# Kernel tuning notes

Hardware: AMD Instinct MI355X
Metric: run time of the kernel (lower is better)

Reference implementation:

```python
import math
import jax, jax.numpy as jnp
from jax import lax

D_MODEL = 1024
BATCH = 2
SEQ = 16384
DEPTH = 2
DEC_BATCH = 16
DEC_SEQ = 2048

HEAD_DIM = 64
N_EVEN = (DEPTH + 1) // 2
N_ODD = DEPTH // 2
DA_HEADS = 4
DA_VDIM = 2 * HEAD_DIM
DA_QK = DA_HEADS * 2 * HEAD_DIM
DA_V = DA_HEADS * DA_VDIM
HY_CH = D_MODEL // 2
HY_ORDER = 2
HY_BANDS = 8
HY_EMB = 1 + 2 * HY_BANDS
HY_HIDDEN = 64
HY_FAST_DECAY = 0.3
HY_SLOW_DECAY = 1.5
HY_TARGET = 1e-2
EVEN_IN = 2 * DA_QK + DA_V + 3 * HY_CH
EVEN_OUT = DA_V + HY_CH
NA_HEADS = 8
GRID_W = 64
NA_ROWS_MAX = 8
NA_COLS = 16
NA_W = NA_HEADS * HEAD_DIM
WG_HEADS = 8
WG_KV_HEADS = 2
WG_WINDOW = 128
WG_BLOCK = 128
WG_Q = WG_HEADS * HEAD_DIM
WG_KV = WG_KV_HEADS * HEAD_DIM
ODD_IN = 3 * NA_W + WG_Q + 2 * WG_KV
ODD_OUT = NA_W + WG_Q
T5_BUCKETS = 32
T5_MAX_DIST = 128
T5_HEADS = 8
N_MEM = 256
MEM_HEADS = 4
MEM_W = MEM_HEADS * HEAD_DIM
D_FF = 4 * D_MODEL
Q_BLOCK = 128
EPS = 1e-6
NEG_INF = -1e30


def rms_f32(x, g):
    xf = x.astype(jnp.float32)
    return xf * lax.rsqrt(jnp.mean(xf * xf, axis=-1, keepdims=True) + EPS) * g.astype(jnp.float32)


def rmsnorm(x, g):
    return rms_f32(x, g).astype(x.dtype)


def t5_bucket(rel):
    half = T5_BUCKETS // 2
    exact = half // 2
    n = jnp.abs(rel)
    nf = jnp.maximum(n, 1).astype(jnp.float32)
    large = exact + (jnp.log(nf / exact) / math.log(T5_MAX_DIST / exact) * (half - exact)).astype(jnp.int32)
    large = jnp.minimum(large, half - 1)
    return jnp.where(rel > 0, half, 0) + jnp.where(n < exact, n, large)


def lambda_init(layer):
    return 0.8 - 0.6 * math.exp(-0.3 * layer)


def diff_attention(q, k, v, lam, q_gain, k_gain, sub_gain, t5_table, lam_init):
    B, L = q.shape[:2]
    nb = L // Q_BLOCK
    q = rms_f32(q, q_gain) * (HEAD_DIM ** -0.5)
    k = rms_f32(k, k_gain)
    v = v.astype(jnp.float32)
    lf = lam.astype(jnp.float32)
    lam_val = jnp.exp(jnp.sum(lf[0] * lf[1])) - jnp.exp(jnp.sum(lf[2] * lf[3])) + lam_init
    qb = jnp.moveaxis(q.reshape(B, nb, Q_BLOCK, DA_HEADS, 2, HEAD_DIM), 1, 0)
    kpos = jnp.arange(L, dtype=jnp.int32)
    table = t5_table.astype(jnp.float32)

    def block(args):
        i, qi = args
        qpos = i * Q_BLOCK + jnp.arange(Q_BLOCK, dtype=jnp.int32)
        bias = table[t5_bucket(kpos[None, :] - qpos[:, None])]
        bias = jnp.transpose(bias, (2, 0, 1)).reshape(DA_HEADS, 2, Q_BLOCK, L)
        s = jnp.einsum('bqhmd,bkhmd->bhmqk', qi, k) + bias[None]
        p = jax.nn.softmax(s, axis=-1)
        a = p[:, :, 0] - lam_val * p[:, :, 1]
        return jnp.einsum('bhqk,bkhd->bqhd', a, v)

    o = lax.map(block, (jnp.arange(nb, dtype=jnp.int32), qb))
    o = jnp.moveaxis(o, 0, 1).reshape(B, L, DA_HEADS, DA_VDIM)
    o = rms_f32(o, sub_gain) * (1.0 - lam_init)
    return o.reshape(B, L, DA_V)


def hyena_filters(L, w1, b1, freq, w2, b2, w3):
    t_idx = jnp.arange(L, dtype=jnp.float32)
    t01 = t_idx / max(L - 1, 1)
    w = 2.0 * math.pi * t_idx / L
    f = jnp.linspace(1e-4, HY_BANDS - 1, HY_BANDS, dtype=jnp.float32)
    ang = w[:, None] * f[None, :]
    z = jnp.concatenate([t01[:, None], jnp.cos(ang), -jnp.sin(ang)], axis=-1)
    fr = freq.astype(jnp.float32)
    h = jnp.sin(fr[0] * (z @ w1.astype(jnp.float32) + b1.astype(jnp.float32)))
    h = jnp.sin(fr[1] * (h @ w2.astype(jnp.float32) + b2.astype(jnp.float32)))
    h = (h @ w3.astype(jnp.float32)).reshape(L, HY_ORDER, 2, HY_CH)
    min_decay = math.log(HY_TARGET) / HY_SLOW_DECAY
    max_decay = math.log(HY_TARGET) / HY_FAST_DECAY
    deltas = jnp.abs(jnp.linspace(min_decay, max_decay, HY_CH, dtype=jnp.float32))
    h = h * jnp.exp(-t01[:, None] * deltas[None, :])[:, None, None, :]
    fwd, bwd = h[:, :, 0], h[:, :, 1]
    k2 = jnp.concatenate([fwd, jnp.zeros((1, HY_ORDER, HY_CH), jnp.float32), bwd[1:][::-1]], axis=0)
    k2 = k2 / jnp.sum(jnp.abs(k2), axis=0, keepdims=True)
    return jnp.fft.rfft(k2, n=2 * L, axis=0)


def hyena_mixer(u, conv_w, conv_b, skip, kf):
    L = u.shape[1]
    up = jnp.pad(u, ((0, 0), (1, 1), (0, 0)))
    uc = up[:, :-2] * conv_w[0] + up[:, 1:-1] * conv_w[1] + up[:, 2:] * conv_w[2] + conv_b
    v, x1, x2 = jnp.split(uc.astype(jnp.float32), 3, axis=-1)
    sk = skip.astype(jnp.float32)
    z = v
    for o, gate in enumerate((x1, x2)):
        zc = jnp.fft.irfft(jnp.fft.rfft(z, n=2 * L, axis=1) * kf[:, o][None], n=2 * L, axis=1)[:, :L]
        z = gate * (zc + sk[o] * z)
    return z


def neighbourhood_attention(q, k, v, q_gain, k_gain, rpb):
    B, L = q.shape[:2]
    rows = L // GRID_W
    kr = min(NA_ROWS_MAX, rows)
    q = rms_f32(q, q_gain) * (HEAD_DIM ** -0.5)
    k = rms_f32(k, k_gain).reshape(B, rows, GRID_W, NA_HEADS, HEAD_DIM)
    v = v.astype(jnp.float32).reshape(B, rows, GRID_W, NA_HEADS, HEAD_DIM)
    qr = jnp.moveaxis(q.reshape(B, rows, GRID_W, NA_HEADS, HEAD_DIM), 1, 0)
    cols = jnp.arange(GRID_W, dtype=jnp.int32)
    c_start = jnp.clip(cols - NA_COLS // 2, 0, GRID_W - NA_COLS)
    idx_c = c_start[:, None] + jnp.arange(NA_COLS, dtype=jnp.int32)[None, :]
    dc = idx_c - cols[:, None] + (NA_COLS - 1)
    rpb_f = rpb.astype(jnp.float32)

    def row(args):
        r, qi = args
        r_start = jnp.clip(r - kr // 2, 0, rows - kr)
        kg = lax.dynamic_slice_in_dim(k, r_start, kr, axis=1)[:, :, idx_c]
        vg = lax.dynamic_slice_in_dim(v, r_start, kr, axis=1)[:, :, idx_c]
        dr = r_start + jnp.arange(kr, dtype=jnp.int32) - r + (NA_ROWS_MAX - 1)
        bias = rpb_f[:, dr[None, :, None], dc[:, None, :]]
        s = jnp.einsum('bchd,bicjhd->bhcij', qi, kg) + bias[None]
        p = jax.nn.softmax(s.reshape(B, NA_HEADS, GRID_W, kr * NA_COLS), axis=-1).reshape(s.shape)
        return jnp.einsum('bhcij,bicjhd->bchd', p, vg)

    o = lax.map(row, (jnp.arange(rows, dtype=jnp.int32), qr))
    return jnp.moveaxis(o, 0, 1).reshape(B, L, NA_W)


def window_gqa(q, k, v, q_gain, k_gain, sink, t5_table):
    B, L = q.shape[:2]
    nb = L // WG_BLOCK
    grp = WG_HEADS // WG_KV_HEADS
    q = (rms_f32(q, q_gain) * (HEAD_DIM ** -0.5)).reshape(B, nb, WG_BLOCK, WG_KV_HEADS, grp, HEAD_DIM)
    k = rms_f32(k, k_gain)
    v = v.astype(jnp.float32)

    def band(t):
        tp = jnp.pad(t, ((0, 0), (WG_BLOCK, WG_BLOCK), (0, 0), (0, 0)))
        tp = tp.reshape(B, nb + 2, WG_BLOCK, WG_KV_HEADS, HEAD_DIM)
        return jnp.concatenate([tp[:, :-2], tp[:, 1:-1], tp[:, 2:]], axis=2)

    kb, vb = band(k), band(v)
    qi = jnp.arange(WG_BLOCK, dtype=jnp.int32)
    ki = jnp.arange(3 * WG_BLOCK, dtype=jnp.int32)
    rel = ki[None, :] - WG_BLOCK - qi[:, None]
    bias = t5_table.astype(jnp.float32)[t5_bucket(rel)]
    bias = jnp.transpose(bias, (2, 0, 1)).reshape(WG_KV_HEADS, grp, WG_BLOCK, 3 * WG_BLOCK)
    kpos = jnp.arange(nb, dtype=jnp.int32)[:, None] * WG_BLOCK - WG_BLOCK + ki[None, :]
    valid = (jnp.abs(rel) <= WG_WINDOW)[None] & ((kpos >= 0) & (kpos < L))[:, None, :]
    s = jnp.einsum('bnqgrd,bnkgd->bngrqk', q, kb) + bias[None, None]
    s = jnp.where(valid[None, :, None, None], s, NEG_INF)
    sink_l = jnp.broadcast_to(sink.astype(jnp.float32).reshape(WG_KV_HEADS, grp, 1, 1), s.shape[:-1] + (1,))
    p = jax.nn.softmax(jnp.concatenate([s, sink_l], axis=-1), axis=-1)[..., :-1]
    o = jnp.einsum('bngrqk,bnkgd->bnqgrd', p, vb)
    return o.reshape(B, L, WG_Q)


def memory_attention(x, mem, norm_g, mem_norm_g, wq, wkv, wo, qg, kg):
    B, L, _ = x.shape
    M = mem.shape[1]
    h = rmsnorm(x, norm_g)
    m = rmsnorm(mem, mem_norm_g)
    q = rms_f32((h @ wq).reshape(B, L, MEM_HEADS, HEAD_DIM), qg) * (HEAD_DIM ** -0.5)
    kv = (m @ wkv).reshape(B, M, 2, MEM_HEADS, HEAD_DIM)
    k = rms_f32(kv[:, :, 0], kg)
    v = kv[:, :, 1].astype(jnp.float32)
    p = jax.nn.softmax(jnp.einsum('blhd,bmhd->bhlm', q, k), axis=-1)
    o = jnp.einsum('bhlm,bmhd->blhd', p, v).reshape(B, L, MEM_W)
    return o.astype(x.dtype) @ wo


def sq_relu_mlp(x, g, w1, w2):
    h = rmsnorm(x, g) @ w1
    return jnp.square(jax.nn.relu(h)) @ w2


def trunk(x, mem, t5_table, norm_mix, norm_mem, norm_memkv, norm_mlp,
          w_in_even, da_q_gain, da_k_gain, da_lambda, da_sub_gain,
          hy_conv_w, hy_conv_b, hy_w1, hy_b1, hy_freq, hy_w2, hy_b2, hy_w3, hy_skip, w_out_even,
          w_in_odd, na_q_gain, na_k_gain, na_rpb, wg_q_gain, wg_k_gain, wg_sink, w_out_odd,
          mem_wq, mem_wkv, mem_wo, mem_q_gain, mem_k_gain, mlp_w1, mlp_w2):
    B, L, _ = x.shape
    for layer in range(DEPTH):
        h = rmsnorm(x, norm_mix[layer])
        if layer % 2 == 0:
            j = layer // 2
            proj = h @ w_in_even[j]
            qa, ka, va, ub = jnp.split(proj, [DA_QK, 2 * DA_QK, 2 * DA_QK + DA_V], axis=-1)
            oa = diff_attention(qa.reshape(B, L, DA_HEADS, 2, HEAD_DIM),
                                ka.reshape(B, L, DA_HEADS, 2, HEAD_DIM),
                                va.reshape(B, L, DA_HEADS, DA_VDIM),
                                da_lambda[j], da_q_gain[j], da_k_gain[j], da_sub_gain[j],
                                t5_table, lambda_init(layer))
            kf = hyena_filters(L, hy_w1[j], hy_b1[j], hy_freq[j], hy_w2[j], hy_b2[j], hy_w3[j])
            ob = hyena_mixer(ub, hy_conv_w[j], hy_conv_b[j], hy_skip[j], kf)
            mix = jnp.concatenate([oa, ob], axis=-1).astype(x.dtype) @ w_out_even[j]
        else:
            j = layer // 2
            proj = h @ w_in_odd[j]
            qc, kc, vc, qd, kd, vd = jnp.split(
                proj, [NA_W, 2 * NA_W, 3 * NA_W, 3 * NA_W + WG_Q, 3 * NA_W + WG_Q + WG_KV], axis=-1)
            oc = neighbourhood_attention(qc.reshape(B, L, NA_HEADS, HEAD_DIM),
# ... rest of the reference not shown
```

## Files before the change

kernel.hip:

```cpp
#include <hip/hip_runtime.h>
#include <hip/hip_cooperative_groups.h>
#include <cstdio>
namespace cg = cooperative_groups;

#define DI __device__ __forceinline__
#define PROBE 0
typedef unsigned short bf16_t;
using bf16x8 = __attribute__((ext_vector_type(8))) short;
using s16x4 = __attribute__((ext_vector_type(4))) short;
using f32x4 = __attribute__((ext_vector_type(4))) float;
#define MFMA16(a, b, c) __builtin_amdgcn_mfma_f32_16x16x32_bf16((a), (b), (c), 0, 0, 0)

constexpr int NTHR = 512;
constexpr int T_ALL = 65536;
constexpr int T_P = 32768;
constexpr int LP = 16384, LS = 2048;
constexpr int DM = 1024;
constexpr float EPS = 1e-6f;
constexpr float LOG2E = 1.4426950408889634f;
constexpr float QSCALE = 0.125f * 1.4426950408889634f;
constexpr int SMEM_BYTES = 144 * 1024;
constexpr size_t MiB = (size_t)1 << 20;

constexpr size_t WS_XB = 0;
// ... 442 lines not shown
      S8_BAR; S8_WAIT_L(0); S8_MMA(1, 0, At, B0); S8_BAR; S8_SCHED;
      S8_STAGE(S8_SB(0, 1), b2 + hstepB, voffB);
      S8_WAIT_V(6); S8_BAR; S8_MMA(1, 1, At, B1); S8_BAR;
      S8_LDB(B0, 1, 0); S8_SCHED; S8_LDA(At, 1, 0); S8_STAGE(S8_SA(0, 1), a2 + hstepA, voffA);
      S8_WAIT_L(8); S8_BAR; S8_WAIT_L(0); S8_MMA(0, 0, At, B0); S8_BAR; S8_SCHED;
      S8_LDB(B1, 1, 1); S8_STAGE(S8_SB(1, 0), b3, voffB);
      S8_BAR; S8_WAIT_L(0); S8_MMA(0, 1, At, B1); S8_BAR;
      S8_LDA(At, 1, 1); S8_STAGE(S8_SA(1, 0), a3, voffA);
      S8_BAR; S8_WAIT_L(0); S8_MMA(1, 0, At, B0); S8_BAR; S8_SCHED;
      S8_STAGE(S8_SB(1, 1), b3 + hstepB, voffB);
      S8_WAIT_V(6); S8_BAR; S8_MMA(1, 1, At, B1); S8_BAR;
    }
#ifndef S8_NOEPI
    { const int lane2 = opaque((int)__builtin_amdgcn_mbcnt_hi(~0u, __builtin_amdgcn_mbcnt_lo(~0u, 0u))); s8_epilogue<NAT>(acc, seg, cur.m0, wr, lane2 & 15, lane2 >> 4); }
#else
    if (seg.type == 77) *(f32x4*)(seg.xout + fr) = acc[0][0][0][0] + acc[1][1][3][1] + acc[0][1][2][0] + acc[1][0][1][1];
#endif
    if (!has_next) break;
#pragma unroll
    for (int a = 0; a < 2; ++a)
#pragma unroll
      for (int b = 0; b < 2; ++b)
#pragma unroll
        for (int m = 0; m < 4; ++m)
#pragma unroll
          for (int n = 0; n < 2; ++n) acc[a][b][m][n] = (f32x4){0.f, 0.f, 0.f, 0.f};
    cur = nxt; ++ui;
    seg = segfn(cur, wc);
  }
  S8_WAIT_V(0);
  if (wr == 0) S8_BAR;
  S8_BAR;
}

enum { AM_MEM = 0, AM_DIFF = 1, AM_WG = 2, AM_NA = 3 };
constexpr int ATT_LUT_OFS = 73728;
constexpr int ATT_O0_OFS = 77824;

template <int VD, int MODE>
DI void attn_core(char* smem, const bf16_t* Q, int ldq, const bf16_t* K, int ldk, const bf16_t* Vt, int ldv,
                  int qpos0, int kbeg, int kend, int nrows, float sink_l2, float (&O)[2][VD / 16][4]) {
  constexpr int NDB = VD / 16;
  constexpr int STAGE = 8192 + VD * 128;
  constexpr int NL = 1 + VD / 64;
  extern __shared__ __attribute__((aligned(16))) char shm[];
  const int tid = opaque((int)threadIdx.x), lane = tid & 63, wave = tid >> 6;
  const int l16 = lane & 15, g = lane >> 4;
  const float* lut = (const float*)(smem + ATT_LUT_OFS);
  bf16x8 qf[2][2];
#pragma unroll
  for (int qb = 0; qb < 2; ++qb)
#pragma unroll
    for (int kk = 0; kk < 2; ++kk) qf[qb][kk] = *(const bf16x8*)(Q + (size_t)(32 * wave + 16 * qb + l16) * ldq + 32 * kk + 8 * g);
  float m[2] = {-1e30f, -1e30f}, l[2] = {0.f, 0.f};
#pragma unroll
  for (int qb = 0; qb < 2; ++qb)
#pragma unroll
    for (int db = 0; db < NDB; ++db)
#pragma unroll
      for (int r = 0; r < 4; ++r) O[qb][db][r] = 0.f;
  const int wq0 = qpos0 + 32 * wave;
  const int srow = 8 * wave + (lane >> 3);
  const int schunk = (lane & 7) ^ (lane >> 3);
#define ATT_ISSUE(k0_, st_) do { \
    __builtin_amdgcn_global_load_lds((const unsigned*)(K + (size_t)((k0_) + srow) * ldk + 8 * schunk), (__attribute__((address_space(3))) unsigned*)(shm + (st_) * STAGE + wave * 1024), 16, 0, 0); \
    __builtin_amdgcn_global_load_lds((const unsigned*)(Vt + (size_t)(srow) * ldv + (k0_) + 8 * schunk), (__attribute__((address_space(3))) unsigned*)(shm + (st_) * STAGE + 8192 + wave * 1024), 16, 0, 0); \
    if (VD == 128) __builtin_amdgcn_global_load_lds((const unsigned*)(Vt + (size_t)(srow + 64) * ldv + (k0_) + 8 * schunk), (__attribute__((address_space(3))) unsigned*)(shm + (st_) * STAGE + 8192 + 8192 + wave * 1024), 16, 0, 0); } while (0)
  const int ntile = (kend - kbeg) >> 6;
  ATT_ISSUE(kbeg, 0);
  if (ntile > 1) { ATT_ISSUE(kbeg + 64, 1); asm volatile("s_waitcnt vmcnt(%0)" :: "n"(NL) : "memory"); }
  else asm volatile("s_waitcnt vmcnt(0)" ::: "memory");
  __builtin_amdgcn_s_barrier();
  int it = 0, st = 0;
  for (int k0 = kbeg; k0 < kend; k0 += 64, ++it) {
    { const int st2 = (st >= 1) ? st - 1 : 2; if (it + 2 < ntile) ATT_ISSUE(k0 + 128, st2); }
    const char* Ks = shm + st * STAGE; const char* Vs = Ks + 8192;
    bool active = true;
    if (MODE == AM_WG) active = !(k0 + 63 < wq0 - 128 || k0 > wq0 + 31 + 128);
    int na_rs = 0; const int qr = wq0 >> 6, kr = k0 >> 6;
    if (MODE == AM_NA) { na_rs = min(max(qr - 4, 0), nrows - 8); active = (kr >= na_rs && kr < na_rs + 8); }
    if (active) {
      f32x4 S[2][4];
#pragma unroll
      for (int kb = 0; kb < 4; ++kb) {
        bf16x8 kf0 = *(const bf16x8*)(Ks + (16 * kb + l16) * 128 + ((g ^ (l16 & 7)) << 4));
        bf16x8 kf1 = *(const bf16x8*)(Ks + (16 * kb + l16) * 128 + (((4 + g) ^ (l16 & 7)) << 4));
#pragma unroll
        for (int qb = 0; qb < 2; ++qb) {
          f32x4 z = (f32x4){0.f, 0.f, 0.f, 0.f};
          z = MFMA16(kf0, qf[qb][0], z);
          S[qb][kb] = MFMA16(kf1, qf[qb][1], z);
        }
      }
      float coff = 0.f;
      bool lut_tile = false;
      if (MODE == AM_DIFF) {
        if (k0 + 63 - wq0 <= -128) coff = lut[0];
        else if (k0 - (wq0 + 31) >= 128) coff = lut[256];
        else lut_tile = true;
      }
#pragma unroll
      for (int qb = 0; qb < 2; ++qb) {
        const int q = wq0 + 16 * qb + l16;
        if ((MODE == AM_DIFF && lut_tile) || MODE == AM_WG) {
#pragma unroll
          for (int kb = 0; kb < 4; ++kb)
#pragma unroll
            for (int r = 0; r < 4; ++r) {
              const int rel = k0 + 16 * kb + 4 * g + r - q;
              const int rc = min(max(rel, -128), 128);
              float s = S[qb][kb][r] + lut[rc + 128];
              if (MODE == AM_WG && (rel > 128 || rel < -128)) s = -1e30f;
              S[qb][kb][r] = s;
            }
        } else if (MODE == AM_NA) {
          const int qc = q & 63;
          const int cs = min(max(qc - 8, 0), 48);
          const int dr = kr - qr + 7;
#pragma unroll
          for (int kb = 0; kb < 4; ++kb)
#pragma unroll
            for (int r = 0; r < 4; ++r) {
              const int kc = 16 * kb + 4 * g + r;
              const bool ok = (kc >= cs) && (kc < cs + 16);
              const int dc = min(max(kc - qc + 15, 0), 30);
              float s = S[qb][kb][r] + lut[dr * 31 + dc];
              S[qb][kb][r] = ok ? s : -1e30f;
            }
        }
      }
      float mx[2];
      bool need = false;
#pragma unroll
      for (int qb = 0; qb < 2; ++qb) {
        float v = -1e30f;
#pragma unroll
        for (int kb = 0; kb < 4; ++kb) v = fmaxf(v, fmaxf(fmaxf(S[qb][kb][0], S[qb][kb][1]), fmaxf(S[qb][kb][2], S[qb][kb][3])));
        v = fmaxf(v, __shfl_xor(v, 16)); v = fmaxf(v, __shfl_xor(v, 32));
        v += coff;
        mx[qb] = v;
        need = need || (v > m[qb] + 8.0f);
      }
      if (__any(need)) {
#pragma unroll
        for (int qb = 0; qb < 2; ++qb) {
          const float mn = fmaxf(m[qb], mx[qb]);
          const float alpha = ex2(m[qb] - mn);
          m[qb] = mn;
          l[qb] *= alpha;
#pragma unroll
          for (int db = 0; db < NDB; ++db)
#pragma unroll
            for (int r = 0; r < 4; ++r) O[qb][db][r] *= alpha;
        }
      }
#pragma unroll
      for (int qb = 0; qb < 2; ++qb) {
        const float mo = m[qb] - coff;
        float ps = 0.f;
#pragma unroll
        for (int kb = 0; kb < 4; ++kb)
#pragma unroll
          for (int r = 0; r < 4; ++r) { float p = ex2(S[qb][kb][r] - mo); S[qb][kb][r] = p; ps += p; }
        l[qb] += ps;
      }
#pragma unroll
      for (int ks = 0; ks < 2; ++ks) {
        bf16x8 pf[2];
#pragma unroll
        for (int qb = 0; qb < 2; ++qb) {
          uint4 u;
          u.x = pack2(S[qb][2 * ks][0], S[qb][2 * ks][1]); u.y = pack2(S[qb][2 * ks][2], S[qb][2 * ks][3]);
          u.z = pack2(S[qb][2 * ks + 1][0], S[qb][2 * ks + 1][1]); u.w = pack2(S[qb][2 * ks + 1][2], S[qb][2 * ks + 1][3]);
          pf[qb] = __builtin_bit_cast(bf16x8, u);
        }
#pragma unroll
        for (int db = 0; db < NDB; ++db) {
          const char* vrow = Vs + (16 * db + l16) * 128 + 8 * (g & 1);
          uint2 v0 = *(const uint2*)(vrow + (((4 * ks + (g >> 1)) ^ (l16 & 7)) << 4));
          uint2 v1 = *(const uint2*)(vrow + (((4 * ks + 2 + (g >> 1)) ^ (l16 & 7)) << 4));
          uint4 u; u.x = v0.x; u.y = v0.y; u.z = v1.x; u.w = v1.y;
          bf16x8 vf = __builtin_bit_cast(bf16x8, u);
#pragma unroll
          for (int qb = 0; qb < 2; ++qb) {
            f32x4 o = (f32x4){O[qb][db][0], O[qb][db][1], O[qb][db][2], O[qb][db][3]};
            o = MFMA16(vf, pf[qb], o);
            O[qb][db][0] = o[0]; O[qb][db][1] = o[1]; O[qb][db][2] = o[2]; O[qb][db][3] = o[3];
          }
        }
      }
    }
    if (it + 2 < ntile) asm volatile("s_waitcnt vmcnt(%0)" :: "n"(NL) : "memory");
    else asm volatile("s_waitcnt vmcnt(0)" ::: "memory");
    asm volatile("s_waitcnt lgkmcnt(0)" ::: "memory");
    __builtin_amdgcn_s_barrier();
    st = (st == 2) ? 0 : st + 1;
  }
#pragma unroll
  for (int qb = 0; qb < 2; ++qb) {
    float lt = l[qb];
    lt += __shfl_xor(lt, 16); lt += __shfl_xor(lt, 32);
    if (MODE == AM_WG) lt += ex2(sink_l2 - m[qb]);
    const float inv = 1.0f / lt;
#pragma unroll
    for (int db = 0; db < NDB; ++db)
#pragma unroll
      for (int r = 0; r < 4; ++r) O[qb][db][r] *= inv;
  }
}

template <int NDB>
DI void attn_store(bf16_t* dst, int ld, const float (&O)[2][NDB][4]) {
  const int lane = threadIdx.x & 63, wave = threadIdx.x >> 6, l16 = lane & 15, g = lane >> 4;
#pragma unroll
  for (int qb = 0; qb < 2; ++qb)
#pragma unroll
    for (int db = 0; db < NDB; ++db) {
      uint2 v; v.x = pack2(O[qb][db][0], O[qb][db][1]); v.y = pack2(O[qb][db][2], O[qb][db][3]);
      *(uint2*)(dst + (size_t)(32 * wave + 16 * qb + l16) * ld + 16 * db + 4 * g) = v;
    }
}

DI void seq_of_row(int row0, int& L, int& seq_row0, int& b_glob) {
  if (row0 < T_P) { L = LP; int b = row0 >> 14; seq_row0 = b << 14; b_glob = b; }
  else { L = LS; int b = (row0 - T_P) >> 11; seq_row0 = T_P + (b << 11); b_glob = 2 + b; }
}

DI void diff_item(char* smem, const Params& p, int item, bool dry = false) {
  bf16_t* QA = (bf16_t*)(p.ws + WS_R0);
  const bf16_t* KA = (const bf16_t*)((const char*)p.out + 192 * MiB);
  const bf16_t* VAt = (const bf16_t*)(p.ws + WS_R2);
  const float* misc_lut = (const float*)(p.ws + WS_MISC + MS_LUT);
  const float lam = *(const float*)(p.ws + WS_MISC + MS_LAM);
  int h, row0;
  if (item < 512) { h = item & 3; row0 = (item >> 2) * 256; }
  else { int i2 = item - 512; h = i2 & 3; row0 = T_P + (i2 >> 2) * 256; }
  int L, srow0, bg; seq_of_row(row0, L, srow0, bg);
  const int qpos0 = row0 - srow0;
  const bf16_t* Vt = VAt + chm_index(512, srow0, h * 128);
  float O[2][8][4];
  unsigned* o0s = (unsigned*)(smem + ATT_O0_OFS) + threadIdx.x;
  const int tid = threadIdx.x;
#pragma unroll 1
  for (int mp = 0; mp < 2; ++mp) {
    __syncthreads();
    for (int i = tid; i < 257; i += NTHR) ((float*)(smem + ATT_LUT_OFS))[i] = misc_lut[(h * 2 + mp) * 257 + i];
    __syncthreads();
    attn_core<128, AM_DIFF>(smem, QA + (size_t)row0 * 512 + h * 128 + mp * 64, 512, KA + (size_t)srow0 * 512 + h * 128 + mp * 64, 512,
                            Vt, L, qpos0, 0, L, 0, 0.f, O);
    if (mp == 0) {
#pragma unroll
      for (int qb = 0; qb < 2; ++qb)
#pragma unroll
        for (int db = 0; db < 8; ++db) { o0s[((qb * 8 + db) * 2) * NTHR] = pack2(O[qb][db][0], O[qb][db][1]); o0s[((qb * 8 + db) * 2 + 1) * NTHR] = pack2(O[qb][db][2], O[qb][db][3]); }
    }
  }
  const int tid2 = opaque((int)threadIdx.x);
  const int lane = tid2 & 63, l16 = lane & 15, g = lane >> 4;
  const float* sg = p.in[13];
#pragma unroll
// ... 192 lines not shown
    constexpr int CHK = NP < 8 ? NP : 8;
#pragma unroll 1
    for (int rep = 0; rep < ((PROBE & 64) ? 2 : 1); ++rep) {
      asum0 = 0.f; asum1 = 0.f;
#pragma unroll 1
      for (int i0 = 0; i0 < NP; i0 += CHK) {
        float acc[CHK][4][2];
#pragma unroll
        for (int i = 0; i < CHK; ++i)
#pragma unroll
          for (int q = 0; q < 4; ++q) { acc[i][q][0] = 0.f; acc[i][q][1] = 0.f; }
#pragma unroll 1
        for (int j = 0; j < 64; ++j) {
          const float w0 = sm_w3[j], w1 = sm_w3[64 + j], w2 = sm_w3[128 + j], w3v = sm_w3[192 + j];
          const unsigned* hp = (const unsigned*)(h2b + (size_t)j * L) + tid + NTHR * i0;
#pragma unroll
          for (int i = 0; i < CHK; ++i) {
            const unsigned hv = hp[NTHR * i];
            const float h0 = __uint_as_float(hv << 16), h1 = __uint_as_float(hv & 0xffff0000u);
            acc[i][0][0] += h0 * w0; acc[i][0][1] += h1 * w0; acc[i][1][0] += h0 * w1; acc[i][1][1] += h1 * w1;
            acc[i][2][0] += h0 * w2; acc[i][2][1] += h1 * w2; acc[i][3][0] += h0 * w3v; acc[i][3][1] += h1 * w3v;
          }
        }
#pragma unroll
        for (int i = 0; i < CHK; ++i) {
          const int t0 = 2 * (tid + NTHR * (i0 + i));
          const float d0 = ex2(-(float)t0 * invLm1 * delta * LOG2E), d1 = ex2(-(float)(t0 + 1) * invLm1 * delta * LOG2E);
          const float f00 = acc[i][0][0] * d0, f01 = acc[i][0][1] * d1, b00 = acc[i][1][0] * d0, b01 = acc[i][1][1] * d1;
          const float f10 = acc[i][2][0] * d0, f11 = acc[i][2][1] * d1, b10 = acc[i][3][0] * d0, b11 = acc[i][3][1] * d1;
          *(float2*)(scrF0 + t0) = make_float2(f00, f01); *(float2*)(scrB0 + t0) = make_float2(b00, b01);
          *(float2*)(scrF1 + t0) = make_float2(f10, f11); *(float2*)(scrB1 + t0) = make_float2(b10, b11);
          asum0 += fabsf(f00) + fabsf(f01) + (t0 >= 1 ? fabsf(b00) : 0.f) + fabsf(b01);
          asum1 += fabsf(f10) + fabsf(f11) + (t0 >= 1 ? fabsf(b10) : 0.f) + fabsf(b11);
        }
      }
    }
#pragma unroll
    for (int s = 32; s >= 1; s >>= 1) { asum0 += __shfl_xor(asum0, s); asum1 += __shfl_xor(asum1, s); }
    if ((tid & 63) == 0) { sm_red[tid >> 6] = asum0; sm_red[8 + (tid >> 6)] = asum1; }
    block_sync_global();
  }
#pragma unroll 1
  for (int o = 0; o < 2; ++o) {
    float nrm = 0.f;
#pragma unroll
    for (int w = 0; w < 8; ++w) nrm += sm_red[8 * o + w];
    const float inv_nrm = 1.0f / nrm;
    const float* scrF = o ? scrF1 : scrF0;
    const float* scrB = o ? scrB1 : scrB0;
    const float sk = skp[o * 512 + c];

#pragma unroll 1
    for (int par = 0; par < 2; ++par) {
#pragma unroll 8
      for (int i = 0; i < SPT; ++i) {
        const int n = tid + NTHR * i;
        const float f = scrF[n];
        const float br = (n == 0) ? 0.f : scrB[L - n];
        float2 v;
        if (par == 0) v = make_float2((f + br) * inv_nrm, 0.f);
        else { const float gm = (f - br) * inv_nrm; const float rev = -(float)n / (float)(2 * L); v = make_float2(gm * cos_rev(rev), gm * sin_rev(rev)); }
        buf[PADI(n)] = v;
      }
      __syncthreads();
      fft_fwd<LOGN>(buf, L);
#pragma unroll 8
      for (int i = 0; i < SPT; ++i) scrS[tid + NTHR * i] = buf[PADI(tid + NTHR * i)];
      __syncthreads();
#pragma unroll 1
      for (int sub = 0; sub < NSUB; ++sub) {
        constexpr int BT = 4;
#pragma unroll 1
        for (int i0 = 0; i0 < EPT; i0 += BT) {
          float2 zz[BT];
          if (o == 0 && par == 0) {
            float ra[BT][3], rb[BT][3];
#pragma unroll
            for (int k = 0; k < BT; ++k) {
              const int e = tid + NTHR * (i0 + k); const int f = e >> LOGN, n = e & (L - 1); const int pp = sub * NB + f;
              loadu3(2 * pp, c, n, ra[k]); loadu3(2 * pp + 1, c, n, rb[k]);
            }
#pragma unroll
            for (int k = 0; k < BT; ++k) {
              const int e = tid + NTHR * (i0 + k); const int f = e >> LOGN, n = e & (L - 1); const int pp = sub * NB + f;
              zz[k] = make_float2(convw(0, ra[k]), convw(0, rb[k]));
              scrZ[(size_t)pp * L + n] = zz[k];
            }
          } else {
#pragma unroll
            for (int k = 0; k < BT; ++k) {
              const int e = tid + NTHR * (i0 + k); const int f = e >> LOGN, n = e & (L - 1); const int pp = sub * NB + f;
              zz[k] = scrZ[(size_t)pp * L + n];
            }
          }
#pragma unroll
          for (int k = 0; k < BT; ++k) {
            const int e = tid + NTHR * (i0 + k); const int n = e & (L - 1);
            float2 z = zz[k];
            if (par == 1) { const float rev = -(float)n / (float)(2 * L); z = cmul(z, make_float2(cos_rev(rev), sin_rev(rev))); }
            buf[PADI(e)] = z;
          }
        }
        __syncthreads();
        if (PROBE & 32) {
          fft_fwd<LOGN>(buf, NB * L); fft_inv<LOGN>(buf, NB * L);
          _Pragma("unroll 1") for (int i = 0; i < EPT; ++i) { const int e = tid + NTHR * i; float2 v = buf[PADI(e)]; buf[PADI(e)] = make_float2(v.x * (1.0f / L), v.y * (1.0f / L)); }
          __syncthreads();
// ... 218 lines not shown
    const float* rs = (const float*)(p.ws + WS_MISC + MS_RS) + (size_t)(layer * 3) * T_ALL;
    auto sf = [&](const SUnit& u, int wc) -> Seg { return seg_inproj(p, layer, u.n0 + 64 * wc, rs); };
    if (layer == 0) {
      gemm_stream<false>(ga, SchedInproj{xc, jx, per, rp, 0, 4}, sf);
      gemm_stream<true>(ga, SchedInproj{xc, jx, per, rp, 4, 8}, sf);
    } else {
      gemm_stream<false>(ga, SchedInproj{xc, jx, per, rp, 0, 4}, sf);
      gemm_stream<true>(ga, SchedInproj{xc, jx, per, rp, 4, 2}, sf);
      gemm_stream<false>(ga, SchedInproj{xc, jx, per, rp, 6, 3}, sf);
    }
  }
  if (layer == 0) {
    const int t2 = blockIdx.x; const int l = t2 / 36, r = t2 % 36;
    GemmArgs ga{(const bf16_t*)(p.ws + WS_R1), nullptr, 1 << 30, DM, W + W_KV + (size_t)(l & 1) * 512 * 1024, DM, DM};
    auto sfm = [&](const SUnit& u, int wc) -> Seg {
      Seg s{}; s.rs = (const float*)(p.ws + WS_MISC + MS_RSM); s.scale = 1.0f;
      const int col0 = u.n0 + 64 * wc;
      if (col0 < 256) { s.type = SEG_NORM; s.dst = (bf16_t*)(p.ws + WS_MISC + MS_MK) + (size_t)l * 18 * 256 * 256; s.ld = 256; s.col = col0; s.gain = p.in[36] + l * 64; }
      else { s.type = SEG_CHMEM; s.dst = (bf16_t*)(p.ws + WS_MISC + MS_MVT) + (size_t)l * 18 * 256 * 256; s.col = col0 - 256; }
      return s; };
    gemm_stream<false>(ga, SchedOne{(r >> 1) * 256, 0, t2 < 72 && (r & 1) == 0}, sfm);
    gemm_stream<true>(ga, SchedOne{(r >> 1) * 256, 256, t2 < 72 && (r & 1) == 1}, sfm);
  }
  (void)smem;
}

DI void phase_mixer0(char* smem, const Params& p) {
#pragma unroll 1
  for (int item = blockIdx.x; item < 2048; item += gridDim.x) {
    const int kind = item >> 9, idx = item & 511;
#ifndef SUBP
#define SUBP -1
#endif
    if (kind == 0 || kind == 2) {
      if (PROBE & 4) diff_item(smem, p, (kind == 2 ? 512 : 0) + idx, true);
      diff_item(smem, p, (kind == 2 ? 512 : 0) + idx);
    } else if (kind == 1) {
      if (PROBE & 8) hyena_item<14, 1, 1>(smem, p, idx, 0);
      hyena_item<14, 1, 1>(smem, p, idx, 0);
    } else {
      if (PROBE & 8) hyena_item<11, 4, 2>(smem, p, idx, T_P);
      hyena_item<11, 4, 2>(smem, p, idx, T_P);
    }
  }
}
DI void phase_mixer1(char* smem, const Params& p) {
#pragma unroll 1
  for (int item = blockIdx.x; item < 4096; item += gridDim.x) {
    if (PROBE & 16) { if (item < 2048) na_item(smem, p, item, true); else wg_item(smem, p, item - 2048, true); }
    if (item < 2048) na_item(smem, p, item); else wg_item(smem, p, item - 2048);
  }
}

DI void phase_post(char* smem, const Params& p, int layer) {
  const bf16_t* W = (const bf16_t*)(p.ws + WS_W);
  float* RS = (float*)(p.ws + WS_MISC + MS_RS);
  bf16_t* XB = (bf16_t*)(p.ws + WS_XB);
  bf16_t* H = (bf16_t*)(p.ws + (layer == 0 ? WS_H_L0 : WS_H_L1));
  bf16_t* QM = (bf16_t*)(p.ws + WS_QM);
  const int wn = (threadIdx.x >> 6) & 1;
#pragma unroll 1
  for (int mt = blockIdx.x; mt < 256; mt += gridDim.x) {
    const int m0 = mt * 256;
    if (layer == 0) {
      const bf16_t* OBt = (const bf16_t*)(p.ws + WS_R3);
      bf16_t* OB = (bf16_t*)(p.ws + WS_R1);
      const int tid = threadIdx.x;
#pragma unroll 1
      for (int chunk = 0; chunk < 4; ++chunk) {
        __syncthreads();
        {
          const int c = tid >> 2, part = tid & 3;
          const uint4* src = (const uint4*)(OBt + chm_index(512, m0, chunk * 128 + c) + part * 64);
#pragma unroll
          for (int i = 0; i < 8; ++i) *(uint4*)(smem + c * 528 + part * 128 + i * 16) = src[i];
        }
        __syncthreads();
#pragma unroll 2
        for (int it = 0; it < 8; ++it) {
          const int item = it * NTHR + tid; const int t = item & 255, c8 = item >> 8;
          unsigned short v[8];
#pragma unroll
          for (int j = 0; j < 8; ++j) v[j] = *(const unsigned short*)(smem + (c8 * 8 + j) * 528 + t * 2);
          uint4 u; u.x = v[0] | ((unsigned)v[1] << 16); u.y = v[2] | ((unsigned)v[3] << 16); u.z = v[4] | ((unsigned)v[5] << 16); u.w = v[6] | ((unsigned)v[7] << 16);
          *(uint4*)(OB + (size_t)(m0 + t) * 512 + chunk * 128 + c8 * 8) = u;
        }
      }
      __syncthreads();
    }
#ifndef CHAINP
#define CHAINP -1
#endif
    if (CHAINP < 0 || CHAINP == 1) {
      GemmArgs ga{(const bf16_t*)(p.ws + WS_R0), (const bf16_t*)(p.ws + (layer == 0 ? WS_R1 : WS_R3)), 512, 512, W + (layer == 0 ? W_OUTE : W_OUTO), DM, DM};
      Seg s{}; s.type = SEG_RESID; s.xin0 = layer == 0 ? p.in[0] : nullptr; s.xin1 = layer == 0 ? p.in[1] : nullptr;
      s.xout = p.out; s.xb = XB; s.rs_out = RS + (size_t)(layer * 3 + 1) * T_ALL;
      gemm_stream<false>(ga, SchedRow{m0, 4}, [&](const SUnit& u, int wc) -> Seg { Seg t = s; t.col = u.n0 + 64 * wc; return t; });
    }
    block_sync_global();
    if (CHAINP < 0 || CHAINP == 2) {
      GemmArgs ga{XB, nullptr, 1 << 30, DM, W + W_Q + (size_t)layer * 256 * 1024, DM, DM};
      Seg s{}; s.type = SEG_NORM; s.rs = RS + (size_t)(layer * 3 + 1) * T_ALL; s.dst = QM; s.ld = 256; s.gain = p.in[35] + layer * 64; s.scale = QSCALE;
      gemm_stream<false>(ga, SchedRow{m0, 1}, [&](const SUnit& u, int wc) -> Seg { Seg t = s; t.col = u.n0 + 64 * wc; return t; });
    }
    block_sync_global();
    if (CHAINP < 0 || CHAINP == 3) mem_attn_tile(smem, p, layer, m0);
    block_sync_global();
    if (CHAINP < 0 || CHAINP == 4) {
      GemmArgs ga{QM, nullptr, 1 << 30, 256, W + W_O + (size_t)layer * 1024 * 256, 256, 256};
      Seg s{}; s.type = SEG_RESID; s.xout = p.out; s.xb = XB; s.rs_out = RS + (size_t)(layer * 3 + 2) * T_ALL;
      gemm_stream<false>(ga, SchedRow{m0, 4}, [&](const SUnit& u, int wc) -> Seg { Seg t = s; t.col = u.n0 + 64 * wc; return t; });
    }
    block_sync_global();
    if (CHAINP < 0 || CHAINP == 5) _Pragma("unroll 1") for (int hc = 0; hc < 4; ++hc) {
      {
        GemmArgs ga{XB, nullptr, 1 << 30, DM, W + W_1 + (size_t)layer * 4096 * 1024 + (size_t)hc * 1024 * 1024, DM, DM};
        Seg s{}; s.type = SEG_MLP1; s.rs = RS + (size_t)(layer * 3 + 2) * T_ALL; s.dst = H; s.ld = 1024;
        gemm_stream<false>(ga, SchedRow{m0, 4}, [&](const SUnit& u, int wc) -> Seg { Seg t = s; t.col = u.n0 + 64 * wc; return t; });
      }
      block_sync_global();
      {
        GemmArgs ga{H, nullptr, 1 << 30, 1024, W + W_2 + (size_t)layer * 4096 * 1024 + (size_t)hc * 1024, 4096, 1024};
        Seg s{}; s.type = SEG_RESID; s.xout = p.out;
        if (hc == 3 && layer == 0) { s.xb = XB; s.rs_out = RS + (size_t)3 * T_ALL; }
        gemm_stream<false>(ga, SchedRow{m0, 4}, [&](const SUnit& u, int wc) -> Seg { Seg t = s; t.col = u.n0 + 64 * wc; return t; });
      }
      block_sync_global();
    }
  }
  (void)wn;
}

__global__ void __launch_bounds__(NTHR) fwd_kernel(Params p, int ph_lo, int ph_hi) {
  extern __shared__ __attribute__((aligned(16))) char smem[];
#define RUN_PHASE(i_, call_) if (ph_lo <= (i_) && (i_) <= ph_hi) { if ((i_) > ph_lo) { __threadfence(); cg::this_grid().sync(); } call_; }
  RUN_PHASE(0, phase_prep(smem, p))
  if (PROBE & 1) { __syncthreads(); phase_prep(smem, p); }
  RUN_PHASE(1, phase_inproj(smem, p, 0))
  if (PROBE & 2) { __syncthreads(); phase_inproj(smem, p, 0); }
  RUN_PHASE(2, phase_mixer0(smem, p))
  RUN_PHASE(3, phase_post(smem, p, 0))
  RUN_PHASE(4, phase_inproj(smem, p, 1))
  if (PROBE & 2) { __syncthreads(); phase_inproj(smem, p, 1); }
  RUN_PHASE(5, phase_mixer1(smem, p))
  RUN_PHASE(6, phase_post(smem, p, 1))
}

#ifndef ONE_LAUNCH
#define ONE_LAUNCH 1
#endif

extern "C" void kernel_launch(void* const* d_in, const int* in_sizes, int n_in, void* d_out, int out_size, void* d_ws, size_t ws_size,
                              hipStream_t stream) {
  static int grid = 0;
  if (grid == 0) {
    if (n_in != 39 || ws_size < WS_NEED || out_size != T_ALL * DM) { fprintf(stderr, "kernel_launch: unexpected shapes n_in %d ws %zu out %d\n", n_in, ws_size, out_size); grid = -1; return; }
    if (hipFuncSetAttribute((const void*)fwd_kernel, hipFuncAttributeMaxDynamicSharedMemorySize, SMEM_BYTES) != hipSuccess) { fprintf(stderr, "hipFuncSetAttribute failed\n"); grid = -1; return; }
    int dev = 0, cus = 0, per_cu = 0;
    hipGetDevice(&dev);
    hipDeviceGetAttribute(&cus, hipDeviceAttributeMultiprocessorCount, dev);
    hipOccupancyMaxActiveBlocksPerMultiprocessor(&per_cu, (const void*)fwd_kernel, NTHR, SMEM_BYTES);
    if (per_cu < 1 || cus < 1) { fprintf(stderr, "occupancy query: %d blocks/CU, %d CUs\n", per_cu, cus); grid = -1; return; }
    grid = cus;
  }
  if (grid < 0) return;
  Params p{};
  for (int i = 0; i < 39; ++i) p.in[i] = (const float*)d_in[i];
  p.out = (float*)d_out; p.ws = (char*)d_ws;
#if ONE_LAUNCH
  int lo = 0, hi = 6;
  void* args[] = {&p, &lo, &hi};
  hipError_t e = hipLaunchCooperativeKernel((const void*)fwd_kernel, dim3(grid), dim3(NTHR), args, SMEM_BYTES, stream);
  if (e != hipSuccess) fprintf(stderr, "cooperative launch failed: %s\n", hipGetErrorString(e));
#else
  for (int ph = 0; ph <= 6; ++ph) hipLaunchKernelGGL(fwd_kernel, dim3(grid), dim3(NTHR), SMEM_BYTES, stream, p, ph, ph);
#endif
}
```

Measured before the change: 10.69 ms.

## Fold softmax shift into MFMA init, row-sum via MFMA, and widen MLP chunks

The attention core now seeds the QK MFMA accumulator with the negated running max and takes the softmax row sum from an MFMA against a ones vector. This drops per-element subtractions and the cross-lane reductions for l, with rescaling applied only when the tile max exceeds a threshold. Separately, the post phase is split into two grid-synced phases (output projection, then memory attention plus MLP), and the MLP runs in two 2048-wide chunks across two H buffers instead of four 1024-wide ones. A Hyena loop unroll drops from 8 to 2. The risks are bf16 rounding in the MFMA-computed row sum, which uses rounded probabilities, and extra workspace use from hardcoded H offsets.

```diff
diff --git a/kernel.hip b/kernel.hip
--- a/kernel.hip
+++ b/kernel.hip
@@ -518,13 +518,17 @@
   for (int qb = 0; qb < 2; ++qb)
 #pragma unroll
     for (int kk = 0; kk < 2; ++kk) qf[qb][kk] = *(const bf16x8*)(Q + (size_t)(32 * wave + 16 * qb + l16) * ldq + 32 * kk + 8 * g);
-  float m[2] = {-1e30f, -1e30f}, l[2] = {0.f, 0.f};
-#pragma unroll
-  for (int qb = 0; qb < 2; ++qb)
-#pragma unroll
-    for (int db = 0; db < NDB; ++db)
-#pragma unroll
-      for (int r = 0; r < 4; ++r) O[qb][db][r] = 0.f;
+  float m[2] = {-1e30f, -1e30f};
+  f32x4 Oa[2][NDB], Ol[2];
+#pragma unroll
+  for (int qb = 0; qb < 2; ++qb) {
+    Ol[qb] = (f32x4){0.f, 0.f, 0.f, 0.f};
+#pragma unroll
+    for (int db = 0; db < NDB; ++db) Oa[qb][db] = (f32x4){0.f, 0.f, 0.f, 0.f};
+  }
+  bf16x8 ones;
+#pragma unroll
+  for (int j = 0; j < 8; ++j) ones[j] = (short)0x3F80;
   const int wq0 = qpos0 + 32 * wave;
   const int srow = 8 * wave + (lane >> 3);
   const int schunk = (lane & 7) ^ (lane >> 3);
@@ -546,18 +550,6 @@
     int na_rs = 0; const int qr = wq0 >> 6, kr = k0 >> 6;
     if (MODE == AM_NA) { na_rs = min(max(qr - 4, 0), nrows - 8); active = (kr >= na_rs && kr < na_rs + 8); }
     if (active) {
-      f32x4 S[2][4];
-#pragma unroll
-      for (int kb = 0; kb < 4; ++kb) {
-        bf16x8 kf0 = *(const bf16x8*)(Ks + (16 * kb + l16) * 128 + ((g ^ (l16 & 7)) << 4));
-        bf16x8 kf1 = *(const bf16x8*)(Ks + (16 * kb + l16) * 128 + (((4 + g) ^ (l16 & 7)) << 4));
-#pragma unroll
-        for (int qb = 0; qb < 2; ++qb) {
-          f32x4 z = (f32x4){0.f, 0.f, 0.f, 0.f};
-          z = MFMA16(kf0, qf[qb][0], z);
-          S[qb][kb] = MFMA16(kf1, qf[qb][1], z);
-        }
-      }
       float coff = 0.f;
       bool lut_tile = false;
       if (MODE == AM_DIFF) {
@@ -565,6 +557,21 @@
         else if (k0 - (wq0 + 31) >= 128) coff = lut[256];
         else lut_tile = true;
       }
+      float nsh[2];
+#pragma unroll
+      for (int qb = 0; qb < 2; ++qb) nsh[qb] = (m[qb] > -1e29f) ? (coff - m[qb]) : 0.f;
+      f32x4 S[2][4];
+#pragma unroll
+      for (int kb = 0; kb < 4; ++kb) {
+        bf16x8 kf0 = *(const bf16x8*)(Ks + (16 * kb + l16) * 128 + ((g ^ (l16 & 7)) << 4));
+        bf16x8 kf1 = *(const bf16x8*)(Ks + (16 * kb + l16) * 128 + (((4 + g) ^ (l16 & 7)) << 4));
+#pragma unroll
+        for (int qb = 0; qb < 2; ++qb) {
+          f32x4 z = (f32x4){nsh[qb], nsh[qb], nsh[qb], nsh[qb]};
+          z = MFMA16(kf0, qf[qb][0], z);
+          S[qb][kb] = MFMA16(kf1, qf[qb][1], z);
+        }
+      }
 #pragma unroll
       for (int qb = 0; qb < 2; ++qb) {
         const int q = wq0 + 16 * qb + l16;
@@ -575,9 +582,9 @@
             for (int r = 0; r < 4; ++r) {
               const int rel = k0 + 16 * kb + 4 * g + r - q;
               const int rc = min(max(rel, -128), 128);
-              float s = S[qb][kb][r] + lut[rc + 128];
-              if (MODE == AM_WG && (rel > 128 || rel < -128)) s = -1e30f;
-              S[qb][kb][r] = s;
+              float sv = S[qb][kb][r] + lut[rc + 128];
+              if (MODE == AM_WG && (rel > 128 || rel < -128)) sv = -1e30f;
+              S[qb][kb][r] = sv;
             }
         } else if (MODE == AM_NA) {
           const int qc = q & 63;
@@ -590,8 +597,8 @@
               const int kc = 16 * kb + 4 * g + r;
               const bool ok = (kc >= cs) && (kc < cs + 16);
               const int dc = min(max(kc - qc + 15, 0), 30);
-              float s = S[qb][kb][r] + lut[dr * 31 + dc];
-              S[qb][kb][r] = ok ? s : -1e30f;
+              float sv = S[qb][kb][r] + lut[dr * 31 + dc];
+              S[qb][kb][r] = ok ? sv : -1e30f;
             }
         }
       }
@@ -603,33 +610,31 @@
 #pragma unroll
         for (int kb = 0; kb < 4; ++kb) v = fmaxf(v, fmaxf(fmaxf(S[qb][kb][0], S[qb][kb][1]), fmaxf(S[qb][kb][2], S[qb][kb][3])));
         v = fmaxf(v, __shfl_xor(v, 16)); v = fmaxf(v, __shfl_xor(v, 32));
-        v += coff;
         mx[qb] = v;
-        need = need || (v > m[qb] + 8.0f);
+        need = need || (m[qb] <= -1e29f) || (v > 8.0f);
       }
       if (__any(need)) {
 #pragma unroll
         for (int qb = 0; qb < 2; ++qb) {
-          const float mn = fmaxf(m[qb], mx[qb]);
-          const float alpha = ex2(m[qb] - mn);
-          m[qb] = mn;
-          l[qb] *= alpha;
-#pragma unroll
-          for (int db = 0; db < NDB; ++db)
-#pragma unroll
-            for (int r = 0; r < 4; ++r) O[qb][db][r] *= alpha;
-        }
-      }
-#pragma unroll
-      for (int qb = 0; qb < 2; ++qb) {
-        const float mo = m[qb] - coff;
-        float ps = 0.f;
+          const bool lf = (m[qb] <= -1e29f);
+          const float delta = lf ? mx[qb] : fmaxf(mx[qb], 0.f);
+          const float alpha = lf ? 0.f : ex2(-delta);
+          m[qb] = lf ? (mx[qb] + coff) : (m[qb] + delta);
+          Ol[qb] *= alpha;
+#pragma unroll
+          for (int db = 0; db < NDB; ++db) Oa[qb][db] *= alpha;
+#pragma unroll
+          for (int kb = 0; kb < 4; ++kb)
+#pragma unroll
+            for (int r = 0; r < 4; ++r) S[qb][kb][r] -= delta;
+        }
+      }
+#pragma unroll
+      for (int qb = 0; qb < 2; ++qb)
 #pragma unroll
         for (int kb = 0; kb < 4; ++kb)
 #pragma unroll
-          for (int r = 0; r < 4; ++r) { float p = ex2(S[qb][kb][r] - mo); S[qb][kb][r] = p; ps += p; }
-        l[qb] += ps;
-      }
+          for (int r = 0; r < 4; ++r) S[qb][kb][r] = ex2(S[qb][kb][r]);
 #pragma unroll
       for (int ks = 0; ks < 2; ++ks) {
         bf16x8 pf[2];
@@ -639,6 +644,7 @@
           u.x = pack2(S[qb][2 * ks][0], S[qb][2 * ks][1]); u.y = pack2(S[qb][2 * ks][2], S[qb][2 * ks][3]);
           u.z = pack2(S[qb][2 * ks + 1][0], S[qb][2 * ks + 1][1]); u.w = pack2(S[qb][2 * ks + 1][2], S[qb][2 * ks + 1][3]);
           pf[qb] = __builtin_bit_cast(bf16x8, u);
+          Ol[qb] = MFMA16(ones, pf[qb], Ol[qb]);
         }
 #pragma unroll
         for (int db = 0; db < NDB; ++db) {
@@ -648,11 +654,7 @@
           uint4 u; u.x = v0.x; u.y = v0.y; u.z = v1.x; u.w = v1.y;
           bf16x8 vf = __builtin_bit_cast(bf16x8, u);
 #pragma unroll
-          for (int qb = 0; qb < 2; ++qb) {
-            f32x4 o = (f32x4){O[qb][db][0], O[qb][db][1], O[qb][db][2], O[qb][db][3]};
-            o = MFMA16(vf, pf[qb], o);
-            O[qb][db][0] = o[0]; O[qb][db][1] = o[1]; O[qb][db][2] = o[2]; O[qb][db][3] = o[3];
-          }
+          for (int qb = 0; qb < 2; ++qb) Oa[qb][db] = MFMA16(vf, pf[qb], Oa[qb][db]);
         }
       }
     }
@@ -664,14 +666,13 @@
   }
 #pragma unroll
   for (int qb = 0; qb < 2; ++qb) {
-    float lt = l[qb];
-    lt += __shfl_xor(lt, 16); lt += __shfl_xor(lt, 32);
+    float lt = Ol[qb][0];
     if (MODE == AM_WG) lt += ex2(sink_l2 - m[qb]);
     const float inv = 1.0f / lt;
 #pragma unroll
     for (int db = 0; db < NDB; ++db)
 #pragma unroll
-      for (int r = 0; r < 4; ++r) O[qb][db][r] *= inv;
+      for (int r = 0; r < 4; ++r) O[qb][db][r] = Oa[qb][db][r] * inv;
   }
 }
 
@@ -970,7 +971,7 @@
 
 #pragma unroll 1
     for (int par = 0; par < 2; ++par) {
-#pragma unroll 8
+#pragma unroll 2
       for (int i = 0; i < SPT; ++i) {
         const int n = tid + NTHR * i;
         const float f = scrF[n];
@@ -1295,17 +1296,18 @@
   }
 }
 
-DI void phase_post(char* smem, const Params& p, int layer) {
+DI void phase_post(char* smem, const Params& p, int layer, int part) {
   const bf16_t* W = (const bf16_t*)(p.ws + WS_W);
   float* RS = (float*)(p.ws + WS_MISC + MS_RS);
   bf16_t* XB = (bf16_t*)(p.ws + WS_XB);
-  bf16_t* H = (bf16_t*)(p.ws + (layer == 0 ? WS_H_L0 : WS_H_L1));
+  bf16_t* H0 = (bf16_t*)(p.ws + 195 * MiB);
+  bf16_t* H1 = (bf16_t*)(p.ws + 323 * MiB);
   bf16_t* QM = (bf16_t*)(p.ws + WS_QM);
   const int wn = (threadIdx.x >> 6) & 1;
 #pragma unroll 1
   for (int mt = blockIdx.x; mt < 256; mt += gridDim.x) {
     const int m0 = mt * 256;
-    if (layer == 0) {
+    if (layer == 0 && part == 0) {
       const bf16_t* OBt = (const bf16_t*)(p.ws + WS_R3);
       bf16_t* OB = (bf16_t*)(p.ws + WS_R1);
       const int tid = threadIdx.x;
@@ -1334,13 +1336,13 @@
 #ifndef CHAINP
 #define CHAINP -1
 #endif
-    if (CHAINP < 0 || CHAINP == 1) {
+    if (part == 0) {
       GemmArgs ga{(const bf16_t*)(p.ws + WS_R0), (const bf16_t*)(p.ws + (layer == 0 ? WS_R1 : WS_R3)), 512, 512, W + (layer == 0 ? W_OUTE : W_OUTO), DM, DM};
       Seg s{}; s.type = SEG_RESID; s.xin0 = layer == 0 ? p.in[0] : nullptr; s.xin1 = layer == 0 ? p.in[1] : nullptr;
       s.xout = p.out; s.xb = XB; s.rs_out = RS + (size_t)(layer * 3 + 1) * T_ALL;
       gemm_stream<false>(ga, SchedRow{m0, 4}, [&](const SUnit& u, int wc) -> Seg { Seg t = s; t.col = u.n0 + 64 * wc; return t; });
     }
-    block_sync_global();
+    if (part == 0) continue;
     if (CHAINP < 0 || CHAINP == 2) {
       GemmArgs ga{XB, nullptr, 1 << 30, DM, W + W_Q + (size_t)layer * 256 * 1024, DM, DM};
       Seg s{}; s.type = SEG_NORM; s.rs = RS + (size_t)(layer * 3 + 1) * T_ALL; s.dst = QM; s.ld = 256; s.gain = p.in[35] + layer * 64; s.scale = QSCALE;
@@ -1355,17 +1357,17 @@
       gemm_stream<false>(ga, SchedRow{m0, 4}, [&](const SUnit& u, int wc) -> Seg { Seg t = s; t.col = u.n0 + 64 * wc; return t; });
     }
     block_sync_global();
-    if (CHAINP < 0 || CHAINP == 5) _Pragma("unroll 1") for (int hc = 0; hc < 4; ++hc) {
+    _Pragma("unroll 1") for (int hc = 0; hc < 2; ++hc) {
       {
-        GemmArgs ga{XB, nullptr, 1 << 30, DM, W + W_1 + (size_t)layer * 4096 * 1024 + (size_t)hc * 1024 * 1024, DM, DM};
-        Seg s{}; s.type = SEG_MLP1; s.rs = RS + (size_t)(layer * 3 + 2) * T_ALL; s.dst = H; s.ld = 1024;
-        gemm_stream<false>(ga, SchedRow{m0, 4}, [&](const SUnit& u, int wc) -> Seg { Seg t = s; t.col = u.n0 + 64 * wc; return t; });
+        GemmArgs ga{XB, nullptr, 1 << 30, DM, W + W_1 + (size_t)layer * 4096 * 1024 + (size_t)hc * 2048 * 1024, DM, DM};
+        Seg s{}; s.type = SEG_MLP1; s.rs = RS + (size_t)(layer * 3 + 2) * T_ALL; s.ld = 1024;
+        gemm_stream<false>(ga, SchedRow{m0, 8}, [&](const SUnit& u, int wc) -> Seg { Seg t = s; t.dst = (u.n0 < 1024) ? H0 : H1; t.col = (u.n0 & 1023) + 64 * wc; return t; });
       }
       block_sync_global();
       {
-        GemmArgs ga{H, nullptr, 1 << 30, 1024, W + W_2 + (size_t)layer * 4096 * 1024 + (size_t)hc * 1024, 4096, 1024};
+        GemmArgs ga{H0, H1, 1024, 1024, W + W_2 + (size_t)layer * 4096 * 1024 + (size_t)hc * 2048, 4096, 2048};
         Seg s{}; s.type = SEG_RESID; s.xout = p.out;
-        if (hc == 3 && layer == 0) { s.xb = XB; s.rs_out = RS + (size_t)3 * T_ALL; }
+        if (hc == 1 && layer == 0) { s.xb = XB; s.rs_out = RS + (size_t)3 * T_ALL; }
         gemm_stream<false>(ga, SchedRow{m0, 4}, [&](const SUnit& u, int wc) -> Seg { Seg t = s; t.col = u.n0 + 64 * wc; return t; });
       }
       block_sync_global();
@@ -1382,11 +1384,13 @@
   RUN_PHASE(1, phase_inproj(smem, p, 0))
   if (PROBE & 2) { __syncthreads(); phase_inproj(smem, p, 0); }
   RUN_PHASE(2, phase_mixer0(smem, p))
-  RUN_PHASE(3, phase_post(smem, p, 0))
-  RUN_PHASE(4, phase_inproj(smem, p, 1))
+  RUN_PHASE(3, phase_post(smem, p, 0, 0))
+  RUN_PHASE(4, phase_post(smem, p, 0, 1))
+  RUN_PHASE(5, phase_inproj(smem, p, 1))
   if (PROBE & 2) { __syncthreads(); phase_inproj(smem, p, 1); }
-  RUN_PHASE(5, phase_mixer1(smem, p))
-  RUN_PHASE(6, phase_post(smem, p, 1))
+  RUN_PHASE(6, phase_mixer1(smem, p))
+  RUN_PHASE(7, phase_post(smem, p, 1, 0))
+  RUN_PHASE(8, phase_post(smem, p, 1, 1))
 }
 
 #ifndef ONE_LAUNCH
@@ -1411,11 +1415,11 @@
   for (int i = 0; i < 39; ++i) p.in[i] = (const float*)d_in[i];
   p.out = (float*)d_out; p.ws = (char*)d_ws;
 #if ONE_LAUNCH
-  int lo = 0, hi = 6;
+  int lo = 0, hi = 8;
   void* args[] = {&p, &lo, &hi};
   hipError_t e = hipLaunchCooperativeKernel((const void*)fwd_kernel, dim3(grid), dim3(NTHR), args, SMEM_BYTES, stream);
   if (e != hipSuccess) fprintf(stderr, "cooperative launch failed: %s\n", hipGetErrorString(e));
 #else
-  for (int ph = 0; ph <= 6; ++ph) hipLaunchKernelGGL(fwd_kernel, dim3(grid), dim3(NTHR), SMEM_BYTES, stream, p, ph, ph);
+  for (int ph = 0; ph <= 8; ++ph) hipLaunchKernelGGL(fwd_kernel, dim3(grid), dim3(NTHR), SMEM_BYTES, stream, p, ph, ph);
 #endif
 }
```

New measurement: 10.36 ms. 1.03x faster.
